# Kernel tuning notes

Hardware: AMD Instinct MI355X
Metric: run time of the kernel (lower is better)

Reference implementation:

```python
"""Hybrid causal decoder trunk: 4 interleaved layers.

Layer i uses token mixer (i mod 2):
  even layers: multi-head latent attention (low-rank q and kv compression, decoupled rotary key)
  odd layers:  dilated sliding-window attention, three head groups with (window, dilation)
               pairs (128,1), (512,4), (2048,16), merged per position by softmax denominators.
Every layer: x += mixer(rmsnorm(x)); x += conv_ffn(rmsnorm(x)). Final rmsnorm.

Inputs:  x (BATCH, SEQ, D_MODEL) float32, positions (BATCH, SEQ) int32, plus weights.
Output:  (BATCH, SEQ, D_MODEL).
"""
import jax, jax.numpy as jnp
from jax import lax

D_MODEL = 2048
BATCH = 4
SEQ = 4096
DEPTH = 4

N_MIXERS = 2
N_MLA_LAYERS = (DEPTH + N_MIXERS - 1) // N_MIXERS
N_DIL_LAYERS = DEPTH // N_MIXERS

ROPE_THETA = 500000.0
NORM_EPS = 1e-6
ATTN_BLOCK = 128

MLA_HEADS = 16
MLA_Q_RANK = 512
MLA_KV_RANK = 512
MLA_NOPE = 128
MLA_ROPE = 64
MLA_V = 128

DIL_GROUPS = ((128, 1), (512, 4), (2048, 16))
DIL_HEADS = 16
DIL_HEAD_DIM = 128
DIL_ROT = DIL_HEAD_DIM // 4

FFN_HIDDEN = 5632
CONV_WIDTH = 3


def rms_norm(x, g):
    xf = x.astype(jnp.float32)
    y = xf * lax.rsqrt(jnp.mean(xf * xf, axis=-1, keepdims=True) + NORM_EPS)
    return (y * g.astype(jnp.float32)).astype(x.dtype)


def rope(x, positions):
    r = x.shape[-1]
    inv_freq = ROPE_THETA ** (-jnp.arange(0, r, 2, dtype=jnp.float32) / r)
    ang = positions.astype(jnp.float32)[..., None] * inv_freq
    cos = jnp.cos(ang)[:, :, None, :]
    sin = jnp.sin(ang)[:, :, None, :]
    xf = x.astype(jnp.float32)
    x1, x2 = xf[..., : r // 2], xf[..., r // 2:]
    out = jnp.concatenate([x1 * cos - x2 * sin, x2 * cos + x1 * sin], axis=-1)
    return out.astype(x.dtype)


def partial_rope(x, positions):
    return jnp.concatenate([rope(x[..., :DIL_ROT], positions), x[..., DIL_ROT:]], axis=-1)


def dense_causal_attention(q, k, v, scale):
    B, S, H, Dk = q.shape
    nb = S // ATTN_BLOCK
    qb = q.reshape(B, nb, ATTN_BLOCK, H, Dk).transpose(1, 0, 2, 3, 4)
    k_idx = jnp.arange(S)
    starts = jnp.arange(nb) * ATTN_BLOCK

    def one_block(args):
        q_blk, start = args
        s = jnp.einsum('bqhd,bkhd->bhqk', q_blk, k, preferred_element_type=jnp.float32) * scale
        q_idx = start + jnp.arange(ATTN_BLOCK)
        mask = k_idx[None, :] <= q_idx[:, None]
        s = jnp.where(mask, s, -jnp.inf)
        p = jax.nn.softmax(s, axis=-1).astype(v.dtype)
        return jnp.einsum('bhqk,bkhd->bqhd', p, v)

    out = lax.map(one_block, (qb, starts))
    return out.transpose(1, 0, 2, 3, 4).reshape(B, S, H, v.shape[-1])


def mla_mixer(h, positions, wq_a, q_norm, wq_b, wkv_a, kv_norm, wkv_b, wo):
    B, S, _ = h.shape
    q = (rms_norm(h @ wq_a, q_norm) @ wq_b).reshape(B, S, MLA_HEADS, MLA_NOPE + MLA_ROPE)
    q_nope, q_pe = q[..., :MLA_NOPE], rope(q[..., MLA_NOPE:], positions)
    kv_a = h @ wkv_a
    c_kv = kv_a[..., :MLA_KV_RANK]
    k_pe = rope(kv_a[..., None, MLA_KV_RANK:], positions)
    kv = (rms_norm(c_kv, kv_norm) @ wkv_b).reshape(B, S, MLA_HEADS, MLA_NOPE + MLA_V)
    k_nope, v = kv[..., :MLA_NOPE], kv[..., MLA_NOPE:]
    q_full = jnp.concatenate([q_nope, q_pe], axis=-1)
    k_full = jnp.concatenate(
        [k_nope, jnp.broadcast_to(k_pe, (B, S, MLA_HEADS, MLA_ROPE))], axis=-1)
    o = dense_causal_attention(q_full, k_full, v, (MLA_NOPE + MLA_ROPE) ** -0.5)
    return o.reshape(B, S, MLA_HEADS * MLA_V) @ wo


def dilated_group_attention(q, k, v, window, dilation, scale):
    """Causal dilated window: query t attends to t, t-d, t-2d, ..., t-window.
    Keys are gathered by stride (residue classes mod d), then a banded block
    window of span window//d is applied inside each residue class.
    Returns output (B, S, H, hd) and log softmax denominator (B, S, H)."""
    B, S, H, hd = q.shape
    span = window // dilation
    L = S // dilation
    nb = -(-L // ATTN_BLOCK)
    Lp = nb * ATTN_BLOCK
    Q = ATTN_BLOCK

    def to_residue(t):
        t = t.reshape(B, L, dilation, H, hd).transpose(0, 2, 1, 3, 4).reshape(B * dilation, L, H, hd)
        t = jnp.pad(t, ((0, 0), (0, Lp - L), (0, 0), (0, 0)))
        return t.reshape(B * dilation, nb, Q, H, hd)

    def with_prev(t):
        prev = jnp.pad(t[:, :-1], ((0, 0), (1, 0), (0, 0), (0, 0), (0, 0)))
        return jnp.concatenate([prev, t], axis=2)

    qr = to_residue(q)
    kb = with_prev(to_residue(k))
    vb = with_prev(to_residue(v))
    s = jnp.einsum('nbqhd,nbkhd->nbhqk', qr, kb, preferred_element_type=jnp.float32) * scale
    qi = jnp.arange(Q)[:, None]
    ki = jnp.arange(2 * Q)[None, :]
    dist = qi + Q - ki
    band = (dist >= 0) & (dist <= span)
    has_prev = (jnp.arange(nb) > 0)[:, None, None] | (ki >= Q)[None]
    mask = band[None] & has_prev
    s = jnp.where(mask[None, :, None], s, -jnp.inf)
    lse = jax.nn.logsumexp(s, axis=-1)
    p = jnp.exp(s - lse[..., None]).astype(v.dtype)
    o = jnp.einsum('nbhqk,nbkhd->nbqhd', p, vb)
    o = o.reshape(B * dilation, Lp, H, hd)[:, :L]
    o = o.reshape(B, dilation, L, H, hd).transpose(0, 2, 1, 3, 4).reshape(B, S, H, hd)
    lse = lse.transpose(0, 1, 3, 2).reshape(B * dilation, Lp, H)[:, :L]
    lse = lse.reshape(B, dilation, L, H).transpose(0, 2, 1, 3).reshape(B, S, H)
    return o, lse


def dilated_mixer(h, positions, w_in, wo):
    B, S, _ = h.shape
    G = len(DIL_GROUPS)
    qkv = (h @ w_in).reshape(B, S, G, 3, DIL_HEADS, DIL_HEAD_DIM)
    outs, lses = [], []
    for g, (window, dilation) in enumerate(DIL_GROUPS):
        q = partial_rope(qkv[:, :, g, 0], positions)
        k = partial_rope(qkv[:, :, g, 1], positions)
        v = qkv[:, :, g, 2]
        o, l = dilated_group_attention(q, k, v, window, dilation, DIL_HEAD_DIM ** -0.5)
        outs.append(o)
        lses.append(l)
    alpha = jax.nn.softmax(jnp.stack(lses), axis=0)
    o = jnp.einsum('gbsh,gbshd->bshd', alpha, jnp.stack(outs).astype(jnp.float32)).astype(h.dtype)
    return o.reshape(B, S, DIL_HEADS * DIL_HEAD_DIM) @ wo


def conv_ffn(h, w_up, conv_w, conv_b, w_down):
    S = h.shape[1]
    u = h @ w_up
    up = jnp.pad(u, ((0, 0), (CONV_WIDTH - 1, 0), (0, 0)))
    c = conv_b + up[:, 0:S] * conv_w[0]
    for j in range(1, CONV_WIDTH):
        c = c + up[:, j:j + S] * conv_w[j]
    gate, val = c[..., :FFN_HIDDEN], c[..., FFN_HIDDEN:]
    return (jax.nn.silu(gate) * val) @ w_down


def setup_inputs(seed: int = 0) -> dict:
    key = jax.random.key(seed)
    ks = iter(jax.random.split(key, 32))

    def w(shape, fan_in):
        return jax.random.normal(next(ks), shape, jnp.float32) * fan_in ** -0.5

    def gain(shape):
        return 1.0 + 0.01 * jax.random.normal(next(ks), shape, jnp.float32)

    NA, ND = N_MLA_LAYERS, N_DIL_LAYERS
    G = len(DIL_GROUPS)
    return {
        "x": jax.random.normal(next(ks), (BATCH, SEQ, D_MODEL), jnp.float32),
        "positions": jnp.broadcast_to(jnp.arange(SEQ, dtype=jnp.int32), (BATCH, SEQ)),
        "attn_norm": gain((DEPTH, D_MODEL)),
        "ffn_norm": gain((DEPTH, D_MODEL)),
        "final_norm": gain((D_MODEL,)),
        "mla_wq_a": w((NA, D_MODEL, MLA_Q_RANK), D_MODEL),
        "mla_q_norm": gain((NA, MLA_Q_RANK)),
        "mla_wq_b": w((NA, MLA_Q_RANK, MLA_HEADS * (MLA_NOPE + MLA_ROPE)), MLA_Q_RANK),
        "mla_wkv_a": w((NA, D_MODEL, MLA_KV_RANK + MLA_ROPE), D_MODEL),
        "mla_kv_norm": gain((NA, MLA_KV_RANK)),
        "mla_wkv_b": w((NA, MLA_KV_RANK, MLA_HEADS * (MLA_NOPE + MLA_V)), MLA_KV_RANK),
        "mla_wo": w((NA, MLA_HEADS * MLA_V, D_MODEL), MLA_HEADS * MLA_V),
        "dil_w_in": w((ND, D_MODEL, G * 3 * DIL_HEADS * DIL_HEAD_DIM), D_MODEL),
        "dil_wo": w((ND, DIL_HEADS * DIL_HEAD_DIM, D_MODEL), DIL_HEADS * DIL_HEAD_DIM),
        "ffn_w_up": w((DEPTH, D_MODEL, 2 * FFN_HIDDEN), D_MODEL),
        "ffn_conv_w": w((DEPTH, CONV_WIDTH, 2 * FFN_HIDDEN), CONV_WIDTH),
        "ffn_conv_b": 0.01 * jax.random.normal(next(ks), (DEPTH, 2 * FFN_HIDDEN), jnp.float32),
        "ffn_w_down": w((DEPTH, FFN_HIDDEN, D_MODEL), FFN_HIDDEN),
    }


def reference(x, positions, attn_norm, ffn_norm, final_norm,
              mla_wq_a, mla_q_norm, mla_wq_b, mla_wkv_a, mla_kv_norm, mla_wkv_b, mla_wo,
              dil_w_in, dil_wo,
              ffn_w_up, ffn_conv_w, ffn_conv_b, ffn_w_down):
    for i in range(DEPTH):
        h = rms_norm(x, attn_norm[i])
        j = i // N_MIXERS
        if i % N_MIXERS == 0:
            x = x + mla_mixer(h, positions, mla_wq_a[j], mla_q_norm[j], mla_wq_b[j],
                              mla_wkv_a[j], mla_kv_norm[j], mla_wkv_b[j], mla_wo[j])
        else:
            x = x + dilated_mixer(h, positions, dil_w_in[j], dil_wo[j])
        h = rms_norm(x, ffn_norm[i])
        x = x + conv_ffn(h, ffn_w_up[i], ffn_conv_w[i], ffn_conv_b[i], ffn_w_down[i])
    return rms_norm(x, final_norm)
```

## Files before the change

kernel.hip:

```cpp
#include <hip/hip_runtime.h>
#include <cstdio>
#include <cstdint>
namespace pg8 {
#define PG8_LAS __attribute__((address_space(3)))
typedef unsigned short bf16_t;
typedef short bf16x8 __attribute__((ext_vector_type(8)));
typedef float f32x4 __attribute__((ext_vector_type(4)));
typedef unsigned u32x4 __attribute__((ext_vector_type(4)));
constexpr int BM = 256, BK = 64, HALF = 128, HTB = HALF * BK * 2  , STAGE_BYTES = 8 * HTB, NXCD = 8, WGM = 8;

__host__ __device__ __forceinline__ int lds_byte(int r, int c) { const int st = (r >> 4) * 2 + (c >> 5), rr = r & 15, cc = c & 31, ob = rr * 64 + cc * 2; return st * 1024 + (ob ^ (((ob >> 9) & 1) << 5)); }
__host__ __device__ __forceinline__ void stage_rc(int b, int& R, int& C) { const int st = b / 1024, sb = b % 1024, swz = sb ^ (((sb >> 9) & 1) << 5); R = (st >> 1) * 16 + swz / 64; C = (st & 1) * 32 + (swz % 64) / 2; }
__host__ __device__ __forceinline__ int perm32(int rho) { const int n = rho >> 4, i = rho & 15; return 8 * (i >> 2) + 4 * n + (i & 3); }

struct Unit { int pm, pn; };
struct Gemm { const bf16_t* A; const bf16_t* Bt; int M, N, K; };

struct StaticOrder {
    int nM, nN, nwg, G, c;
    __host__ __device__ void init(int M, int N, int G_, int c_) { nM = M / BM; nN = N / BM; nwg = nM * nN; G = G_; c = c_; }
    __host__ __device__ __forceinline__ bool next(int i, Unit& u) const {
        const long L = (long)i * G + c; if (L >= nwg) return false;
        int wgid = (int)L; { const int q = nwg / NXCD, r = nwg % NXCD, xcd = wgid % NXCD, off = wgid / NXCD; wgid = (xcd < r ? xcd * (q + 1) : r * (q + 1) + (xcd - r) * q) + off; }
        const int nig = WGM * nN, gid = wgid / nig, fm = gid * WGM, gsz = (nM - fm) < WGM ? (nM - fm) : WGM;
// ... 37 lines not shown
            for (int m = 0; m < 4; ++m) { const size_t off = (size_t)(row0 + ai * HALF + m * 16) * ldc + col0;
#pragma unroll
                for (int bj = 0; bj < 2; ++bj)
#pragma unroll
                    for (int n = 0; n < 2; ++n) bs[m][bj][n] = *(const f32x4*)(base + off + bj * HALF + n * 16); }
#pragma unroll
            for (int m = 0; m < 4; ++m) { const size_t off = (size_t)(row0 + ai * HALF + m * 16) * ldc + col0;
#pragma unroll
                for (int bj = 0; bj < 2; ++bj)
#pragma unroll
                    for (int n = 0; n < 2; ++n) *(f32x4*)(out + off + bj * HALF + n * 16) = bs[m][bj][n] + acc[ai][bj][m][n]; }
            asm volatile("" ::: "memory"); }
    }
};

#define PG8_DPP(old_, src_, ctrl_) __uint_as_float((unsigned)__builtin_amdgcn_update_dpp((int)__float_as_uint(old_), (int)__float_as_uint(src_), (ctrl_), 0xF, 0xF, false))
struct EpiUpConv {
    static constexpr bool PERM = true, AFTER_DRAIN = false;
    bf16_t* ACT; float* HALO; float* FIX; const float* cw; const float* cb;
    PG8_LAS float* xh; PG8_LAS float* cwl;
    PG8_NOPRE
    __device__ __forceinline__ void operator()(const f32x4 (&acc)[2][2][4][2], const Unit& u, int wr, int wc, int fr_, int fq_, int ui) const {
        int fr = fr_, fq = fq_; asm volatile("" : "+v"(fr), "+v"(fq));
        const int ch0 = 128 * u.pn + 32 * wc + 8 * fq;
        f32x4 wv = {0.f, 0.f, 0.f, 0.f};
        if (wr == 0) { const int lane = fq * 16 + fr; wv = *(const f32x4*)((wc < 3 ? cw + (size_t)wc * 11264 : cb) + (lane < 32 ? 128 * u.pn + lane * 4 : 5632 + 128 * u.pn + (lane - 32) * 4)); }
        if (fr >= 14) {
#pragma unroll
            for (int ai = 0; ai < 2; ++ai) if (ai == 0 || wr == 0) { PG8_LAS float* b = xh + ((((ai == 0 ? wr : 2) * 4 + wc) * 2 + (fr - 14)) * 4 + fq) * 16;
#pragma unroll
                for (int bj = 0; bj < 2; ++bj)
#pragma unroll
                    for (int n = 0; n < 2; ++n) *(PG8_LAS f32x4*)(b + (bj * 2 + n) * 4) = acc[ai][bj][3][n]; }
            if (wr == 1) { float* hp = HALO + ((size_t)u.pm * 2 + (fr - 14)) * 11264 + ch0;
#pragma unroll
                for (int bj = 0; bj < 2; ++bj)
#pragma unroll
                    for (int n = 0; n < 2; ++n) *(f32x4*)(hp + bj * 5632 + n * 4) = acc[1][bj][3][n]; }
// ... 32 lines not shown
                    } else {
                        f32x4 a;
#pragma unroll
                        for (int k = 0; k < 4; ++k) { const float g = c[0][k]; a[k] = g * __builtin_amdgcn_rcpf(1.0f + __builtin_amdgcn_exp2f(-1.4426950408889634f * g)) * c[1][k]; }
                        u32x2 w; w.x = cvt_pk_bf16(a[0], a[1]); w.y = cvt_pk_bf16(a[2], a[3]);
                        *(u32x2*)(ACT + (size_t)row * 5632 + ch0 + n * 4) = w;
                    }
                    asm volatile("" ::: "memory"); __builtin_amdgcn_sched_barrier(0);
                }
        }
    }
};
struct EpiKpe {
    PG8_NOPRE
    static constexpr bool PERM = true, AFTER_DRAIN = false;
    bf16_t* KPE; const float* cosT; const float* sinT;
    __device__ __forceinline__ void operator()(const f32x4 (&acc)[2][2][4][2], const Unit& u, int wr, int wc, int fr, int fq, int ui) const {
        if (wc != 0) return;
        const int row0 = u.pm * BM + wr * 64 + fr, i0 = 8 * fq;
#pragma unroll
        for (int ai = 0; ai < 2; ++ai)
#pragma unroll
            for (int m = 0; m < 4; ++m) { const int row = row0 + ai * HALF + m * 16;
                const f32x4 c0 = *(const f32x4*)(cosT + (size_t)row * 32 + i0), c1 = *(const f32x4*)(cosT + (size_t)row * 32 + i0 + 4);
                const f32x4 s0 = *(const f32x4*)(sinT + (size_t)row * 32 + i0), s1 = *(const f32x4*)(sinT + (size_t)row * 32 + i0 + 4);
                const f32x4 x1a = acc[ai][0][m][0], x1b = acc[ai][0][m][1], x2a = acc[ai][1][m][0], x2b = acc[ai][1][m][1];
                const f32x4 y1a = x1a * c0 - x2a * s0, y1b = x1b * c1 - x2b * s1, y2a = x2a * c0 + x1a * s0, y2b = x2b * c1 + x1b * s1;
                bf16_t* dst = KPE + (size_t)row * 64 + i0;
                *(u32x4*)dst = pack8bf(y1a, y1b); *(u32x4*)(dst + 32) = pack8bf(y2a, y2b); }
    }
};
struct OneUnit { int pm, pn;
    __device__ __forceinline__ bool next(int i, Unit& u) const { if (i) return false; u.pm = pm; u.pn = pn; return true; }
    __device__ __forceinline__ void a_ready(const Unit&) const {}
    __device__ __forceinline__ void done(const Unit&) const {}
};
struct EpiKvMla {
    PG8_NOPRE
    static constexpr bool PERM = true, AFTER_DRAIN = false;
    bf16_t* KH; bf16_t* VH;
    __device__ __forceinline__ void operator()(const f32x4 (&acc)[2][2][4][2], const Unit& u, int wr, int wc, int fr, int fq, int ui) const {
// ... 26 lines not shown
            for (int ai = 0; ai < 2; ++ai)
#pragma unroll
                for (int m = 0; m < 4; ++m) { const int row = row0 + ai * HALF + m * 16;
                    const f32x4 c0 = *(const f32x4*)(cosT + (size_t)row * 32 + i0), c1 = *(const f32x4*)(cosT + (size_t)row * 32 + i0 + 4);
                    const f32x4 s0 = *(const f32x4*)(sinT + (size_t)row * 32 + i0), s1 = *(const f32x4*)(sinT + (size_t)row * 32 + i0 + 4);
                    const f32x4 x1a = acc[ai][0][m][0], x1b = acc[ai][0][m][1], x2a = acc[ai][1][m][0], x2b = acc[ai][1][m][1];
                    const f32x4 y1a = x1a * c0 - x2a * s0, y1b = x1b * c1 - x2b * s1, y2a = x2a * c0 + x1a * s0, y2b = x2b * c1 + x1b * s1;
                    bf16_t* dst = Q + (size_t)row * 3072 + 2048 + head * 64 + i0;
                    *(u32x4*)dst = pack8bf(y1a, y1b); *(u32x4*)(dst + 32) = pack8bf(y2a, y2b); }
        }
    }
};
struct EpiQkvDil {
    PG8_NOPRE
    static constexpr bool PERM = true, AFTER_DRAIN = false;
    bf16_t* O; const float* cosT; const float* sinT;
    __device__ __forceinline__ void operator()(const f32x4 (&acc)[2][2][4][2], const Unit& u, int wr, int wc, int fr, int fq, int ui) const {
        const int row0 = u.pm * BM + wr * 64 + fr;
        const int g = u.pn / 24, rem = u.pn - g * 24, t = rem >> 3, T = rem & 7, sh = 2 * g;
        const size_t plane = ((size_t)(g * 3 + t) * 16 + 2 * T) * 4;
        if (t == 2 || wc != 0) {
            const int dim0 = wc * 32 + 8 * fq;
#pragma unroll
            for (int ai = 0; ai < 2; ++ai)
#pragma unroll
                for (int m = 0; m < 4; ++m) { const int row = row0 + ai * HALF + m * 16, b = row >> 12, s = row & 4095, sp = ((s & ((1 << sh) - 1)) << (12 - sh)) + (s >> sh);
#pragma unroll
                    for (int bj = 0; bj < 2; ++bj) *(u32x4*)(O + ((plane + bj * 4 + b) * 4096 + sp) * 128 + dim0) = pack8bf(acc[ai][bj][m][0], acc[ai][bj][m][1]); }
        } else {
            const int hh = fq >> 1, i0 = 8 * (fq & 1);
#pragma unroll
            for (int ai = 0; ai < 2; ++ai)
#pragma unroll
                for (int m = 0; m < 4; ++m) { const int row = row0 + ai * HALF + m * 16, b = row >> 12, s = row & 4095, sp = ((s & ((1 << sh) - 1)) << (12 - sh)) + (s >> sh);
                    const f32x4 c0 = *(const f32x4*)(cosT + (size_t)row * 16 + i0), c1 = *(const f32x4*)(cosT + (size_t)row * 16 + i0 + 4);
                    const f32x4 s0 = *(const f32x4*)(sinT + (size_t)row * 16 + i0), s1 = *(const f32x4*)(sinT + (size_t)row * 16 + i0 + 4);
                    const f32x4 x1a = acc[ai][0][m][0], x1b = acc[ai][0][m][1], x2a = acc[ai][1][m][0], x2b = acc[ai][1][m][1];
                    const f32x4 y1a = x1a * c0 - x2a * s0, y1b = x1b * c1 - x2b * s1, y2a = x2a * c0 + x1a * s0, y2b = x2b * c1 + x1b * s1;
                    bf16_t* dst = O + ((plane + hh * 4 + b) * 4096 + sp) * 128 + i0;
                    *(u32x4*)dst = pack8bf(y1a, y1b); *(u32x4*)(dst + 16) = pack8bf(y2a, y2b); }
        }
    }
};

template <class Epi, class Sched, bool ALIGN_EPI = false, bool SP2 = false, int EPI_REP = 1>
__device__ __forceinline__ void gemm_phase(PG8_LAS unsigned char* lds, const Gemm g, const Sched& S, const Epi& E) {
    int tid_ = threadIdx.x; asm volatile("" : "+v"(tid_));
    const int tid = tid_, wid = __builtin_amdgcn_readfirstlane(tid >> 6), lane = tid & 63, wr = wid >> 2, wc = wid & 3, fr = lane & 15, fq = lane >> 4;
    const int K = g.K, nt = K / BK;
    unsigned voffA[2], voffB[2];
#pragma unroll
    for (int i = 0; i < 2; ++i) { int R, C; stage_rc(tid * 16 + i * 8192, R, C); const int Rb = Epi::PERM ? ((R & ~31) + perm32(R & 31)) : R;
// ... 335 lines not shown
constexpr int NQKVA = 1280;
constexpr int NQB = 3072, NKVB = 4096, NDIL = 18432, FF = 5632, NUP = 2 * FF;
constexpr float EPS = 1e-6f;
constexpr size_t MiB = (size_t)1 << 20;
constexpr size_t WS_CTL = 0, CTL_ZERO_BYTES = 64 * 1024;
constexpr size_t WS_COSM = 1 * MiB, WS_SINM = 3 * MiB, WS_COSD = 5 * MiB, WS_SIND = 6 * MiB;
constexpr size_t WS_WMLA = 8 * MiB, WMLA_STRIDE = 20 * MiB, WMLA_QKVA = 0, WMLA_QB = 5 * MiB, WMLA_KVB = 8 * MiB, WMLA_WO = 12 * MiB;
constexpr size_t WS_WDIL = WS_WMLA + 2 * WMLA_STRIDE, WDIL_STRIDE = 80 * MiB, WDIL_IN = 0, WDIL_WO = 72 * MiB;
constexpr size_t WS_WFFN = WS_WDIL + 2 * WDIL_STRIDE, WFFN_STRIDE = 66 * MiB, WFFN_UP = 0, WFFN_DOWN = 44 * MiB;
constexpr size_t WS_H = WS_WFFN + 4 * WFFN_STRIDE;
constexpr size_t WS_S = WS_H + 64 * MiB;
constexpr size_t S_QKVA = 0, S_QN = 80 * MiB, S_CKVN = 96 * MiB, S_KPE = 112 * MiB, S_Q = 114 * MiB, S_KV = 210 * MiB, S_AO_MLA = 338 * MiB;
constexpr size_t S_QKV = 0, S_OG = 576 * MiB, S_LSE = 768 * MiB, S_AO_DIL = 771 * MiB;
constexpr size_t S_U = 0, S_ACT = 352 * MiB;
constexpr size_t WS_HALO = WS_S + 835 * MiB, WS_FIX = WS_HALO + 6 * MiB;
constexpr size_t WS_END = WS_FIX + 6 * MiB;
static_assert(WS_H == 472 * MiB && WS_END == 1383 * MiB, "d_ws map");
constexpr int CW_BAR = 4096;
constexpr int RING_OFF = 0, RING_BYTES = 131072, LDSCTL_OFF = RING_BYTES, MISC_OFF = LDSCTL_OFF + 320, XH_OFF = RING_BYTES + 1024  , CWL_OFF = XH_OFF + 6144  , LDS_BYTES = 163840;
static_assert(CWL_OFF + 8192 <= LDS_BYTES, "LDS map");
static_assert(att::LDS_BYTES <= RING_BYTES && pg8::STAGE_BYTES <= RING_BYTES, "LDS map");

#define GAS __attribute__((address_space(1)))
#define LAS __attribute__((address_space(3)))
typedef unsigned short bf16;
typedef unsigned v4u __attribute__((ext_vector_type(4)));
typedef unsigned v2u __attribute__((ext_vector_type(2)));
typedef float f32x4 __attribute__((ext_vector_type(4)));
typedef GAS unsigned gu32;
#define RLX_AGENT __ATOMIC_RELAXED, __HIP_MEMORY_SCOPE_AGENT
#define LDS_WAIT() asm volatile("s_waitcnt lgkmcnt(0)" ::: "memory")
__device__ __forceinline__ unsigned pk2(float lo, float hi) { return pg8::cvt_pk_bf16(lo, hi); }
__device__ __forceinline__ float bf_lo(unsigned w) { return __uint_as_float(w << 16); }
__device__ __forceinline__ float bf_hi(unsigned w) { return __uint_as_float(w & 0xffff0000u); }
// ... 176 lines not shown
        if (r < 2 * I4) { const int l = r / I4; p0_transpose_item<0>((const float*)karg(11) + (size_t)l * DM * DM, DM, DM, (bf16*)(ws + WS_WMLA + l * WMLA_STRIDE + WMLA_WO), 0, scr, r - l * I4, lane); continue; } r -= 2 * I4;
        if (r < 2 * I3) { const int l = r / I3; p0_transpose_item<0>((const float*)karg(10) + (size_t)l * 512 * NKVB, 512, NKVB, (bf16*)(ws + WS_WMLA + l * WMLA_STRIDE + WMLA_KVB), 0, scr, r - l * I3, lane); continue; } r -= 2 * I3;
        if (r < 2 * I2) { const int l = r / I2; p0_transpose_item<1>((const float*)karg(7) + (size_t)l * 512 * NQB, 512, NQB, (bf16*)(ws + WS_WMLA + l * WMLA_STRIDE + WMLA_QB), 0, scr, r - l * I2, lane); continue; } r -= 2 * I2;
        if (r < 2 * I1) { const int l = r / I1; p0_transpose_item<3>((const float*)karg(8) + (size_t)l * DM * 576, DM, 576, (bf16*)(ws + WS_WMLA + l * WMLA_STRIDE + WMLA_QKVA), 512, scr, r - l * I1, lane); continue; } r -= 2 * I1;
        { const int l = r / I0; p0_transpose_item<0>((const float*)karg(5) + (size_t)l * DM * 512, DM, 512, (bf16*)(ws + WS_WMLA + l * WMLA_STRIDE + WMLA_QKVA), 0, scr, r - l * I0, lane); }
    }
    const int gt = F.vcu * (NWAVES * 64) + tid, NGT = F.G * NWAVES * 64;
    for (int i = gt; i < 2 * 192 * DM / 8; i += NGT) { const int l = i / (192 * DM / 8), e = i - l * (192 * DM / 8), rr = e / (DM / 8), cc = e - rr * (DM / 8), row = rr < 96 ? 1056 + rr : 1184 + (rr - 96);
        *((GAS v4u*)(ws + WS_WMLA + l * WMLA_STRIDE + WMLA_QKVA + (size_t)row * DM * 2) + cc) = (v4u){0u, 0u, 0u, 0u}; }
    const int* pos = (const int*)karg(1);
    for (int i = gt; i < M * 32; i += NGT) { const int row = i >> 5, k = i & 31;
        const double rev = (double)pos[row] * kRopeRev[k]; const float fr = (float)(rev - __builtin_rint(rev));
        const float c = __builtin_amdgcn_cosf(fr), s = __builtin_amdgcn_sinf(fr);
        ((float*)(ws + WS_COSM))[i] = c; ((float*)(ws + WS_SINM))[i] = s;
        if ((k & 1) == 0) { ((float*)(ws + WS_COSD))[row * 16 + (k >> 1)] = c; ((float*)(ws + WS_SIND))[row * 16 + (k >> 1)] = s; } }
    norm_rows_bf16(F, (const float*)karg(0), (const float*)karg(2), (bf16*)(ws + WS_H));
}

__device__ __forceinline__ void mla_mid(Frame& F, int j) {
    LANE_IDS();
    const int gw = ((int)blockIdx.x - 64) * NWAVES + wave, NGW = (F.G - 64) * NWAVES;
    unsigned char* ws = F.wsb;
    const float* qkva = (const float*)(ws + WS_S + S_QKVA);
    bf16* QN = (bf16*)(ws + WS_S + S_QN); bf16* CK = (bf16*)(ws + WS_S + S_CKVN);
    const float* gq = (const float*)karg(6) + j * 512; const float* gk = (const float*)karg(9) + j * 512;
    f32x4 g1[2], g2[2];
#pragma unroll
    for (int t = 0; t < 2; ++t) { g1[t] = *(const f32x4*)(gq + 4 * lane + 256 * t); g2[t] = *(const f32x4*)(gk + 4 * lane + 256 * t); }
    for (int m = gw; m < M; m += NGW) {
        const float* row = qkva + (size_t)m * NQKVA;
        f32x4 a[2], c[2];
// ... 37 lines not shown
    const float* HALO = (const float*)(ws + WS_HALO); const float* FIX = (const float*)(ws + WS_FIX); bf16* ACT = (bf16*)(ws + WS_S + S_ACT);
    const float* cw = (const float*)karg(15) + (size_t)layer * 3 * NUP;
    for (int idx = tid; idx < 2 * (FF / 8); idx += NWAVES * 64) { const int rs = idx / (FF / 8), ch = (idx - rs * (FF / 8)) * 8;
        float o[8];
#pragma unroll
        for (int e = 0; e < 8; e += 4) {
            f32x4 cg = *(const GAS f32x4*)(FIX + ((size_t)pm * 2 + rs) * NUP + ch + e), cv = *(const GAS f32x4*)(FIX + ((size_t)pm * 2 + rs) * NUP + FF + ch + e);
            const f32x4 u1g = *(const GAS f32x4*)(HALO + ((size_t)(pm - 1) * 2 + 1) * NUP + ch + e), u1v = *(const GAS f32x4*)(HALO + ((size_t)(pm - 1) * 2 + 1) * NUP + FF + ch + e);
            const f32x4 u2g = *(const GAS f32x4*)(HALO + ((size_t)(pm - 1) * 2 + 0) * NUP + ch + e), u2v = *(const GAS f32x4*)(HALO + ((size_t)(pm - 1) * 2 + 0) * NUP + FF + ch + e);
            const f32x4 w0g = *(const f32x4*)(cw + ch + e), w0v = *(const f32x4*)(cw + FF + ch + e), w1g = *(const f32x4*)(cw + NUP + ch + e), w1v = *(const f32x4*)(cw + NUP + FF + ch + e);
            if (rs == 0) { cg = cg + w1g * u1g + w0g * u2g; cv = cv + w1v * u1v + w0v * u2v; } else { cg = cg + w0g * u1g; cv = cv + w0v * u1v; }
#pragma unroll
            for (int k = 0; k < 4; ++k) o[e + k] = cg[k] * __builtin_amdgcn_rcpf(1.0f + __builtin_amdgcn_exp2f(-1.4426950408889634f * cg[k])) * cv[k]; }
        v4u w; w.x = pk2(o[0], o[1]); w.y = pk2(o[2], o[3]); w.z = pk2(o[4], o[5]); w.w = pk2(o[6], o[7]);
        *(GAS v4u*)(ACT + ((size_t)pm * 256 + rs) * FF + ch) = w; }
}

struct MlaRef {
    const bf16* Q; const bf16* KV; const bf16* KPE; bf16* AO; int vcu;
    __device__ __forceinline__ att::BlockRef operator()(int i) const {
        const int I = vcu + 256 * (i >> 1), bh = I >> 3, x = I & 7, qb = (i & 1) ? 15 - x : x, b = bh >> 4, h = bh & 15;
        const size_t row0 = (size_t)b * SEQ + (size_t)qb * 256;
        att::BlockRef r; r.Q = Q + row0 * NQB + h * 128; r.Qpe = Q + row0 * NQB + 2048 + h * 64;
        r.K = KV + (size_t)bh * SEQ * 128; r.V = r.K + (size_t)M * DM; r.Kpe = KPE + (size_t)b * SEQ * 64;
        r.O = AO + row0 * DM + h * 128; r.Lse = nullptr; r.P0 = qb * 256; return r;
    }
};
struct DilRef {
    const bf16* QKV; bf16* OG; float* LSE; int vcu, g;
    __device__ __forceinline__ att::BlockRef operator()(int i) const {
// ... 35 lines not shown
    __syncthreads();
    XcdBarrier bar = xcd_barrier_post((unsigned*)(F.ctl + CW_BAR), F.MISC + 8);
#define GRID_BAR() xcd_barrier(bar)
    typedef pg8::StaticOrder SO;
#define GEMMR(EpiT, Aptr, Bptr, N_, K_, Eobj, REP_) do { pg8::Gemm g_{(const bf16*)(Aptr), (const bf16*)(Bptr), M, (N_), (K_)}; SO S_; S_.init(M, (N_), F.G, (int)blockIdx.x); \
        pg8::gemm_phase<EpiT, SO, true, true, REP_>(F.lds + RING_OFF, g_, S_, (Eobj)); } while (0)
#define GEMM(EpiT, Aptr, Bptr, N_, K_, Eobj) GEMMR(EpiT, Aptr, Bptr, N_, K_, Eobj, 1)

    bf16* H = (bf16*)(ws + WS_H);
    const float* cosM = (const float*)(ws + WS_COSM); const float* sinM = (const float*)(ws + WS_SINM);
    const float* cosD = (const float*)(ws + WS_COSD); const float* sinD = (const float*)(ws + WS_SIND);

    p0_prologue(F);
    GRID_BAR();

    for (int j = 0; j < 2; ++j) {
        {
            RELAUNDER();
            const unsigned char* wl = ws + WS_WMLA + j * WMLA_STRIDE;
            float* QKVA = (float*)(ws + WS_S + S_QKVA); bf16* QN = (bf16*)(ws + WS_S + S_QN); bf16* CK = (bf16*)(ws + WS_S + S_CKVN); bf16* KPE = (bf16*)(ws + WS_S + S_KPE);
            bf16* Q = (bf16*)(ws + WS_S + S_Q); bf16* KV = (bf16*)(ws + WS_S + S_KV); bf16* AO = (bf16*)(ws + WS_S + S_AO_MLA);
            if (j > 0) {
            norm_rows_bf16(F, F.out, (const float*)karg(2) + (2 * j) * DM, H); GRID_BAR(); }
            { pg8::EpiF32Store E{QKVA, NQKVA}; GEMM(pg8::EpiF32Store, H, wl + WMLA_QKVA, 1024, DM, E); }
            GRID_BAR();
            if (blockIdx.x < 64) {
                pg8::Gemm g_{(const bf16*)H, (const bf16*)(wl + WMLA_QKVA), M, NQKVA, DM}; pg8::OneUnit S_{(int)blockIdx.x, 4}; pg8::EpiKpe E{KPE, cosM, sinM};
                pg8::gemm_phase<pg8::EpiKpe, pg8::OneUnit, true, true>(F.lds + RING_OFF, g_, S_, E);
            } else mla_mid(F, j);
            GRID_BAR();
            { pg8::EpiQMla E{Q, cosM, sinM}; GEMM(pg8::EpiQMla, QN, wl + WMLA_QB, NQB, 512, E); }
            { pg8::EpiKvMla E{KV, KV + (size_t)M * DM}; GEMM(pg8::EpiKvMla, CK, wl + WMLA_KVB, NKVB, 512, E); }
            GRID_BAR();
            RELAUNDER();
            { att::Prm P{NQB, 128, DM, NQB, 64, 0, SEQ, SEQ, 0.07216878364870322f};
              MlaRef R{Q, KV, KPE, AO, F.vcu};
              attn_run<true, false, false, false>((char*)lds + RING_OFF, P, 4, R);
            }
            GRID_BAR();
            { pg8::EpiRes E{j == 0 ? (const float*)karg(0) : (const float*)F.out, F.out, DM}; GEMM(pg8::EpiRes, AO, wl + WMLA_WO, DM, DM, E); }
            GRID_BAR();
        }
        {
            RELAUNDER();
            const int layer = 2 * j; const unsigned char* wl = ws + WS_WFFN + layer * WFFN_STRIDE;
            bf16* ACT = (bf16*)(ws + WS_S + S_ACT);

            norm_rows_bf16(F, F.out, (const float*)karg(3) + layer * DM, H); GRID_BAR();
            { pg8::EpiUpConv E{ACT, (float*)(ws + WS_HALO), (float*)(ws + WS_FIX), (const float*)karg(15) + (size_t)layer * 3 * NUP, (const float*)karg(16) + (size_t)layer * NUP,
                               (PG8_LAS float*)(F.lds + XH_OFF), (PG8_LAS float*)(F.lds + CWL_OFF)};
              GEMM(pg8::EpiUpConv, H, wl + WFFN_UP, NUP, DM, E);
            }
            GRID_BAR();
            { SO S_; S_.init(M, DM, F.G, (int)blockIdx.x); pg8::Unit u_; for (int i = 0; S_.next(i, u_); ++i) ffn_fixup(F, layer, u_.pm);
              asm volatile("s_waitcnt vmcnt(0)" ::: "memory"); __syncthreads(); }
            { pg8::EpiRes E{F.out, F.out, DM}; GEMM(pg8::EpiRes, ACT, wl + WFFN_DOWN, DM, FF, E); }
            GRID_BAR();
        }
        {
            RELAUNDER();
            const unsigned char* wl = ws + WS_WDIL + j * WDIL_STRIDE;
            bf16* QKV = (bf16*)(ws + WS_S + S_QKV); bf16* OG = (bf16*)(ws + WS_S + S_OG); float* LSE = (float*)(ws + WS_S + S_LSE); bf16* AO = (bf16*)(ws + WS_S + S_AO_DIL);

            norm_rows_bf16(F, F.out, (const float*)karg(2) + (2 * j + 1) * DM, H); GRID_BAR();
            { pg8::EpiQkvDil E{QKV, cosD, sinD}; GEMM(pg8::EpiQkvDil, H, wl + WDIL_IN, NDIL, DM, E);
            }
            GRID_BAR();
#pragma unroll 1
            for (int g = 0; g < 3; ++g) { const int d = 1 << (2 * g);
              att::Prm P{128, 128, 128, 0, 0, 1, SEQ / d, 129, 0.08838834764831845f};
              DilRef R{QKV, OG, LSE, F.vcu, g};
              attn_run<false, true, true, true>((char*)lds + RING_OFF, P, 4, R);
            }
            GRID_BAR();
            dil_merge(F);
            GRID_BAR();
            { pg8::EpiRes E{F.out, F.out, DM}; GEMM(pg8::EpiRes, AO, wl + WDIL_WO, DM, DM, E); }
            GRID_BAR();
        }
        {
            RELAUNDER();
            const int layer = 2 * j + 1; const unsigned char* wl = ws + WS_WFFN + layer * WFFN_STRIDE;
            bf16* ACT = (bf16*)(ws + WS_S + S_ACT);

            norm_rows_bf16(F, F.out, (const float*)karg(3) + layer * DM, H); GRID_BAR();
            { pg8::EpiUpConv E{ACT, (float*)(ws + WS_HALO), (float*)(ws + WS_FIX), (const float*)karg(15) + (size_t)layer * 3 * NUP, (const float*)karg(16) + (size_t)layer * NUP,
                               (PG8_LAS float*)(F.lds + XH_OFF), (PG8_LAS float*)(F.lds + CWL_OFF)};
              GEMM(pg8::EpiUpConv, H, wl + WFFN_UP, NUP, DM, E);
            }
            GRID_BAR();
            { SO S_; S_.init(M, DM, F.G, (int)blockIdx.x); pg8::Unit u_; for (int i = 0; S_.next(i, u_); ++i) ffn_fixup(F, layer, u_.pm);
              asm volatile("s_waitcnt vmcnt(0)" ::: "memory"); __syncthreads(); }
            { pg8::EpiRes E{F.out, F.out, DM}; GEMM(pg8::EpiRes, ACT, wl + WFFN_DOWN, DM, FF, E); }
            GRID_BAR();
        }
    }
    RELAUNDER();
    norm_rows_f32_inplace(F, F.out, (const float*)karg(4));
#undef ws
#undef RELAUNDER
#undef GEMM
#undef GEMMR
#undef GRID_BAR
}

extern "C" void kernel_launch(void* const* d_in, const int* in_sizes, int n_in, void* d_out, int out_size, void* d_ws, size_t ws_size, hipStream_t stream) {
    static int grid = 0;
    if (grid == 0) {
        if (n_in != 18 || in_sizes[0] != M * DM || out_size != M * DM || ws_size < WS_END) {
            fprintf(stderr, "kernel_launch: shape / workspace mismatch (n_in %d, in0 %d, out %d, ws %zu, need %zu); nothing launched\n", n_in, n_in > 0 ? in_sizes[0] : -1, out_size, ws_size, (size_t)WS_END); grid = -1; return; }
        int dev = 0, cus = 0, per_cu = 0;
        if (hipGetDevice(&dev) != hipSuccess || hipDeviceGetAttribute(&cus, hipDeviceAttributeMultiprocessorCount, dev) != hipSuccess) { grid = -1; return; }
        if (hipFuncSetAttribute((const void*)fwd_kernel, hipFuncAttributeMaxDynamicSharedMemorySize, LDS_BYTES) != hipSuccess) { fprintf(stderr, "kernel_launch: hipFuncSetAttribute failed\n"); grid = -1; return; }
// ... 13 lines not shown
```

Measured before the change: 9.395 ms.

## Fuse RMSNorm into residual GEMM epilogues with deferred per-row scaling

Removes the standalone norm_rows passes and their grid barriers. Each residual GEMM epilogue now writes the updated residual and a gain-scaled bf16 copy, plus per-tile partial sums of squares. The next GEMM builds a per-row rsqrt table in LDS and applies it to its accumulators in the epilogue. This saves a full read/write pass over the activations and one grid barrier per sublayer, at the cost of extra epilogue work, partial-sum workspace, and a small change in rounding order.

```diff
diff --git a/kernel.hip b/kernel.hip
--- a/kernel.hip
+++ b/kernel.hip
@@ -75,14 +75,84 @@
     }
 };
 
+__device__ __forceinline__ float sum_fq(float v) {
+    v += __uint_as_float((unsigned)__builtin_amdgcn_ds_swizzle((int)__float_as_uint(v), ((0x10 << 10) | 0x1f)));
+    auto rr = __builtin_amdgcn_permlane32_swap(__float_as_uint(v), __float_as_uint(v), false, false);
+    return __uint_as_float(rr[0]) + __uint_as_float(rr[1]);
+}
+__device__ __forceinline__ float sq4(const f32x4 a) { return (a[0] * a[0] + a[1] * a[1]) + (a[2] * a[2] + a[3] * a[3]); }
+__device__ __forceinline__ void load_rs(float (&r)[2][4], const PG8_LAS float* rsl, int wr, int fr) {
+#pragma unroll
+    for (int ai = 0; ai < 2; ++ai)
+#pragma unroll
+        for (int m = 0; m < 4; ++m) r[ai][m] = rsl[ai * HALF + wr * 64 + m * 16 + fr]; }
+struct EpiResN {
+    PG8_NOPRE
+    static constexpr bool PERM = true, AFTER_DRAIN = false;
+    const float* base; float* out; bf16_t* xb; const float* gain; float* ps; int ldc;
+    __device__ __forceinline__ void operator()(const f32x4 (&acc)[2][2][4][2], const Unit& u, int wr, int wc, int fr, int fq, int ui) const {
+        const int row0 = u.pm * BM + wr * 64 + fr, col0 = u.pn * BM + wc * 32 + 8 * fq;
+        f32x4 g[2][2];
+#pragma unroll
+        for (int bj = 0; bj < 2; ++bj)
+#pragma unroll
+            for (int n = 0; n < 2; ++n) g[bj][n] = *(const f32x4*)(gain + col0 + bj * HALF + n * 4);
+#pragma unroll
+        for (int ai = 0; ai < 2; ++ai) {
+            f32x4 bs[4][2][2];
+#pragma unroll
+            for (int m = 0; m < 4; ++m) { const size_t off = (size_t)(row0 + ai * HALF + m * 16) * ldc + col0;
+#pragma unroll
+                for (int bj = 0; bj < 2; ++bj)
+#pragma unroll
+                    for (int n = 0; n < 2; ++n) bs[m][bj][n] = *(const f32x4*)(base + off + bj * HALF + n * 4); }
+#pragma unroll
+            for (int m = 0; m < 4; ++m) { const int row = row0 + ai * HALF + m * 16; const size_t off = (size_t)row * ldc + col0; float q = 0.f;
+#pragma unroll
+                for (int bj = 0; bj < 2; ++bj) { const f32x4 o0 = bs[m][bj][0] + acc[ai][bj][m][0], o1 = bs[m][bj][1] + acc[ai][bj][m][1]; q += sq4(o0) + sq4(o1);
+                    *(f32x4*)(out + off + bj * HALF) = o0; *(f32x4*)(out + off + bj * HALF + 4) = o1;
+                    *(u32x4*)(xb + off + bj * HALF) = pack8bf(o0 * g[bj][0], o1 * g[bj][1]); }
+                q = sum_fq(q);
+                if (fq == 0) ps[(size_t)row * 32 + u.pn * 4 + wc] = q; }
+            asm volatile("" ::: "memory"); }
+    }
+};
+struct EpiF32Scaled {
+    PG8_NOPRE
+    static constexpr bool PERM = false, AFTER_DRAIN = false;
+    float* C; int ldc; const PG8_LAS float* rsl;
+    __device__ __forceinline__ void operator()(const f32x4 (&acc)[2][2][4][2], const Unit& u, int wr, int wc, int fr, int fq, int ui) const {
+        const int row0 = u.pm * BM + wr * 64 + fr, col0 = u.pn * BM + wc * 32 + 4 * fq;
+        float r[2][4]; load_rs(r, rsl, wr, fr);
+#pragma unroll
+        for (int ai = 0; ai < 2; ++ai)
+#pragma unroll
+            for (int m = 0; m < 4; ++m) { float* rowp = C + (size_t)(row0 + ai * HALF + m * 16) * ldc + col0;
+#pragma unroll
+                for (int bj = 0; bj < 2; ++bj)
+#pragma unroll
+                    for (int n = 0; n < 2; ++n) *(f32x4*)(rowp + bj * HALF + n * 16) = acc[ai][bj][m][n] * r[ai][m]; }
+    }
+};
+
 #define PG8_DPP(old_, src_, ctrl_) __uint_as_float((unsigned)__builtin_amdgcn_update_dpp((int)__float_as_uint(old_), (int)__float_as_uint(src_), (ctrl_), 0xF, 0xF, false))
 struct EpiUpConv {
     static constexpr bool PERM = true, AFTER_DRAIN = false;
     bf16_t* ACT; float* HALO; float* FIX; const float* cw; const float* cb;
-    PG8_LAS float* xh; PG8_LAS float* cwl;
+    PG8_LAS float* xh; PG8_LAS float* cwl; const PG8_LAS float* rsl;
     PG8_NOPRE
-    __device__ __forceinline__ void operator()(const f32x4 (&acc)[2][2][4][2], const Unit& u, int wr, int wc, int fr_, int fq_, int ui) const {
+    __device__ __forceinline__ void operator()(const f32x4 (&acc_)[2][2][4][2], const Unit& u, int wr, int wc, int fr_, int fq_, int ui) const {
         int fr = fr_, fq = fq_; asm volatile("" : "+v"(fr), "+v"(fq));
+        f32x4 (&acc)[2][2][4][2] = const_cast<f32x4 (&)[2][2][4][2]>(acc_);
+        { float r[2][4]; load_rs(r, rsl, wr, fr);
+#pragma unroll
+          for (int ai = 0; ai < 2; ++ai)
+#pragma unroll
+            for (int bj = 0; bj < 2; ++bj)
+#pragma unroll
+                for (int m = 0; m < 4; ++m)
+#pragma unroll
+                    for (int n = 0; n < 2; ++n) acc[ai][bj][m][n] = acc[ai][bj][m][n] * r[ai][m]; }
         const int ch0 = 128 * u.pn + 32 * wc + 8 * fq;
         f32x4 wv = {0.f, 0.f, 0.f, 0.f};
         if (wr == 0) { const int lane = fq * 16 + fr; wv = *(const f32x4*)((wc < 3 ? cw + (size_t)wc * 11264 : cb) + (lane < 32 ? 128 * u.pn + lane * 4 : 5632 + 128 * u.pn + (lane - 32) * 4)); }
@@ -145,17 +215,18 @@
 struct EpiKpe {
     PG8_NOPRE
     static constexpr bool PERM = true, AFTER_DRAIN = false;
-    bf16_t* KPE; const float* cosT; const float* sinT;
+    bf16_t* KPE; const float* cosT; const float* sinT; const PG8_LAS float* rsl;
     __device__ __forceinline__ void operator()(const f32x4 (&acc)[2][2][4][2], const Unit& u, int wr, int wc, int fr, int fq, int ui) const {
         if (wc != 0) return;
         const int row0 = u.pm * BM + wr * 64 + fr, i0 = 8 * fq;
+        float r[2][4]; load_rs(r, rsl, wr, fr);
 #pragma unroll
         for (int ai = 0; ai < 2; ++ai)
 #pragma unroll
             for (int m = 0; m < 4; ++m) { const int row = row0 + ai * HALF + m * 16;
                 const f32x4 c0 = *(const f32x4*)(cosT + (size_t)row * 32 + i0), c1 = *(const f32x4*)(cosT + (size_t)row * 32 + i0 + 4);
                 const f32x4 s0 = *(const f32x4*)(sinT + (size_t)row * 32 + i0), s1 = *(const f32x4*)(sinT + (size_t)row * 32 + i0 + 4);
-                const f32x4 x1a = acc[ai][0][m][0], x1b = acc[ai][0][m][1], x2a = acc[ai][1][m][0], x2b = acc[ai][1][m][1];
+                const f32x4 x1a = acc[ai][0][m][0] * r[ai][m], x1b = acc[ai][0][m][1] * r[ai][m], x2a = acc[ai][1][m][0] * r[ai][m], x2b = acc[ai][1][m][1] * r[ai][m];
                 const f32x4 y1a = x1a * c0 - x2a * s0, y1b = x1b * c1 - x2b * s1, y2a = x2a * c0 + x1a * s0, y2b = x2b * c1 + x1b * s1;
                 bf16_t* dst = KPE + (size_t)row * 64 + i0;
                 *(u32x4*)dst = pack8bf(y1a, y1b); *(u32x4*)(dst + 32) = pack8bf(y2a, y2b); }
@@ -212,10 +283,11 @@
 struct EpiQkvDil {
     PG8_NOPRE
     static constexpr bool PERM = true, AFTER_DRAIN = false;
-    bf16_t* O; const float* cosT; const float* sinT;
+    bf16_t* O; const float* cosT; const float* sinT; const PG8_LAS float* rsl;
     __device__ __forceinline__ void operator()(const f32x4 (&acc)[2][2][4][2], const Unit& u, int wr, int wc, int fr, int fq, int ui) const {
         const int row0 = u.pm * BM + wr * 64 + fr;
         const int g = u.pn / 24, rem = u.pn - g * 24, t = rem >> 3, T = rem & 7, sh = 2 * g;
+        float r[2][4]; load_rs(r, rsl, wr, fr);
         const size_t plane = ((size_t)(g * 3 + t) * 16 + 2 * T) * 4;
         if (t == 2 || wc != 0) {
             const int dim0 = wc * 32 + 8 * fq;
@@ -224,7 +296,7 @@
 #pragma unroll
                 for (int m = 0; m < 4; ++m) { const int row = row0 + ai * HALF + m * 16, b = row >> 12, s = row & 4095, sp = ((s & ((1 << sh) - 1)) << (12 - sh)) + (s >> sh);
 #pragma unroll
-                    for (int bj = 0; bj < 2; ++bj) *(u32x4*)(O + ((plane + bj * 4 + b) * 4096 + sp) * 128 + dim0) = pack8bf(acc[ai][bj][m][0], acc[ai][bj][m][1]); }
+                    for (int bj = 0; bj < 2; ++bj) *(u32x4*)(O + ((plane + bj * 4 + b) * 4096 + sp) * 128 + dim0) = pack8bf(acc[ai][bj][m][0] * r[ai][m], acc[ai][bj][m][1] * r[ai][m]); }
         } else {
             const int hh = fq >> 1, i0 = 8 * (fq & 1);
 #pragma unroll
@@ -233,7 +305,7 @@
                 for (int m = 0; m < 4; ++m) { const int row = row0 + ai * HALF + m * 16, b = row >> 12, s = row & 4095, sp = ((s & ((1 << sh) - 1)) << (12 - sh)) + (s >> sh);
                     const f32x4 c0 = *(const f32x4*)(cosT + (size_t)row * 16 + i0), c1 = *(const f32x4*)(cosT + (size_t)row * 16 + i0 + 4);
                     const f32x4 s0 = *(const f32x4*)(sinT + (size_t)row * 16 + i0), s1 = *(const f32x4*)(sinT + (size_t)row * 16 + i0 + 4);
-                    const f32x4 x1a = acc[ai][0][m][0], x1b = acc[ai][0][m][1], x2a = acc[ai][1][m][0], x2b = acc[ai][1][m][1];
+                    const f32x4 x1a = acc[ai][0][m][0] * r[ai][m], x1b = acc[ai][0][m][1] * r[ai][m], x2a = acc[ai][1][m][0] * r[ai][m], x2b = acc[ai][1][m][1] * r[ai][m];
                     const f32x4 y1a = x1a * c0 - x2a * s0, y1b = x1b * c1 - x2b * s1, y2a = x2a * c0 + x1a * s0, y2b = x2b * c1 + x1b * s1;
                     bf16_t* dst = O + ((plane + hh * 4 + b) * 4096 + sp) * 128 + i0;
                     *(u32x4*)dst = pack8bf(y1a, y1b); *(u32x4*)(dst + 16) = pack8bf(y2a, y2b); }
@@ -599,10 +671,11 @@
 constexpr size_t S_QKV = 0, S_OG = 576 * MiB, S_LSE = 768 * MiB, S_AO_DIL = 771 * MiB;
 constexpr size_t S_U = 0, S_ACT = 352 * MiB;
 constexpr size_t WS_HALO = WS_S + 835 * MiB, WS_FIX = WS_HALO + 6 * MiB;
-constexpr size_t WS_END = WS_FIX + 6 * MiB;
-static_assert(WS_H == 472 * MiB && WS_END == 1383 * MiB, "d_ws map");
+constexpr size_t WS_PS = WS_FIX + 6 * MiB, PS_STRIDE = 2 * MiB;
+constexpr size_t WS_END = WS_PS + 8 * PS_STRIDE;
+static_assert(WS_H == 472 * MiB && WS_END == 1399 * MiB, "d_ws map");
 constexpr int CW_BAR = 4096;
-constexpr int RING_OFF = 0, RING_BYTES = 131072, LDSCTL_OFF = RING_BYTES, MISC_OFF = LDSCTL_OFF + 320, XH_OFF = RING_BYTES + 1024  , CWL_OFF = XH_OFF + 6144  , LDS_BYTES = 163840;
+constexpr int RING_OFF = 0, RING_BYTES = 131072, LDSCTL_OFF = RING_BYTES, MISC_OFF = LDSCTL_OFF + 320, XH_OFF = RING_BYTES + 1024  , CWL_OFF = XH_OFF + 6144  , RSL_OFF = CWL_OFF + 4096  , LDS_BYTES = 163840;
 static_assert(CWL_OFF + 8192 <= LDS_BYTES, "LDS map");
 static_assert(att::LDS_BYTES <= RING_BYTES && pg8::STAGE_BYTES <= RING_BYTES, "LDS map");
 
@@ -809,7 +882,19 @@
         const float c = __builtin_amdgcn_cosf(fr), s = __builtin_amdgcn_sinf(fr);
         ((float*)(ws + WS_COSM))[i] = c; ((float*)(ws + WS_SINM))[i] = s;
         if ((k & 1) == 0) { ((float*)(ws + WS_COSD))[row * 16 + (k >> 1)] = c; ((float*)(ws + WS_SIND))[row * 16 + (k >> 1)] = s; } }
-    norm_rows_bf16(F, (const float*)karg(0), (const float*)karg(2), (bf16*)(ws + WS_H));
+    { const int gwv = F.vcu * NWAVES + wave, NGWv = F.G * NWAVES; const float* x = (const float*)karg(0); const float* gain = (const float*)karg(2); bf16* XB = (bf16*)(ws + WS_H); float* ps0 = (float*)(ws + WS_PS);
+      f32x4 g[8];
+#pragma unroll
+      for (int j = 0; j < 8; ++j) g[j] = *(const f32x4*)(gain + 4 * lane + 256 * j);
+      for (int m = gwv; m < M; m += NGWv) {
+        const GAS f32x4* xr = (const GAS f32x4*)(x + (size_t)m * DM) + lane; f32x4 v[8]; float s = 0.f;
+#pragma unroll
+        for (int j = 0; j < 8; ++j) { v[j] = xr[64 * j]; s += dot4(v[j]); }
+        s = wave_sum(s);
+        GAS v2u* o8 = (GAS v2u*)(XB + (size_t)m * DM) + lane;
+#pragma unroll
+        for (int j = 0; j < 8; ++j) { const f32x4 y = v[j] * g[j]; v2u w; w.x = pk2(y.x, y.y); w.y = pk2(y.z, y.w); o8[64 * j] = w; }
+        if (lane < 32) ps0[(size_t)m * 32 + lane] = lane == 0 ? s : 0.f; } }
 }
 
 __device__ __forceinline__ void mla_mid(Frame& F, int j) {
@@ -877,6 +962,16 @@
             for (int k = 0; k < 4; ++k) o[e + k] = cg[k] * __builtin_amdgcn_rcpf(1.0f + __builtin_amdgcn_exp2f(-1.4426950408889634f * cg[k])) * cv[k]; }
         v4u w; w.x = pk2(o[0], o[1]); w.y = pk2(o[2], o[3]); w.z = pk2(o[4], o[5]); w.w = pk2(o[6], o[7]);
         *(GAS v4u*)(ACT + ((size_t)pm * 256 + rs) * FF + ch) = w; }
+}
+
+__device__ __forceinline__ void row_scale_table(Frame& F, const float* ps, int pm) {
+    LANE_IDS();
+    LAS float* rsl = (LAS float*)(F.lds + RSL_OFF);
+    if (tid < 256) { const GAS f32x4* p = (const GAS f32x4*)(ps + ((size_t)pm * 256 + tid) * 32); float s = 0.f;
+#pragma unroll
+        for (int i = 0; i < 8; ++i) { const f32x4 a = p[i]; s += (a.x + a.y) + (a.z + a.w); }
+        rsl[tid] = __builtin_amdgcn_rsqf(s * (1.0f / DM) + EPS); }
+    __syncthreads();
 }
 
 struct MlaRef {
@@ -942,18 +1037,21 @@
     p0_prologue(F);
     GRID_BAR();
 
+#define PSP(i) ((float*)(ws + WS_PS + (size_t)(i) * PS_STRIDE))
+    const PG8_LAS float* rsl = (const PG8_LAS float*)(F.lds + RSL_OFF);
+    const int my_pm = 8 * ((int)blockIdx.x & 7) + (((int)blockIdx.x >> 3) & 7);
     for (int j = 0; j < 2; ++j) {
         {
             RELAUNDER();
             const unsigned char* wl = ws + WS_WMLA + j * WMLA_STRIDE;
             float* QKVA = (float*)(ws + WS_S + S_QKVA); bf16* QN = (bf16*)(ws + WS_S + S_QN); bf16* CK = (bf16*)(ws + WS_S + S_CKVN); bf16* KPE = (bf16*)(ws + WS_S + S_KPE);
             bf16* Q = (bf16*)(ws + WS_S + S_Q); bf16* KV = (bf16*)(ws + WS_S + S_KV); bf16* AO = (bf16*)(ws + WS_S + S_AO_MLA);
-            if (j > 0) {
-            norm_rows_bf16(F, F.out, (const float*)karg(2) + (2 * j) * DM, H); GRID_BAR(); }
-            { pg8::EpiF32Store E{QKVA, NQKVA}; GEMM(pg8::EpiF32Store, H, wl + WMLA_QKVA, 1024, DM, E); }
+            row_scale_table(F, PSP(4 * j), my_pm);
+            { pg8::EpiF32Scaled E{QKVA, NQKVA, rsl}; GEMM(pg8::EpiF32Scaled, H, wl + WMLA_QKVA, 1024, DM, E); }
             GRID_BAR();
             if (blockIdx.x < 64) {
-                pg8::Gemm g_{(const bf16*)H, (const bf16*)(wl + WMLA_QKVA), M, NQKVA, DM}; pg8::OneUnit S_{(int)blockIdx.x, 4}; pg8::EpiKpe E{KPE, cosM, sinM};
+                row_scale_table(F, PSP(4 * j), (int)blockIdx.x);
+                pg8::Gemm g_{(const bf16*)H, (const bf16*)(wl + WMLA_QKVA), M, NQKVA, DM}; pg8::OneUnit S_{(int)blockIdx.x, 4}; pg8::EpiKpe E{KPE, cosM, sinM, rsl};
                 pg8::gemm_phase<pg8::EpiKpe, pg8::OneUnit, true, true>(F.lds + RING_OFF, g_, S_, E);
             } else mla_mid(F, j);
             GRID_BAR();
@@ -966,33 +1064,29 @@
               attn_run<true, false, false, false>((char*)lds + RING_OFF, P, 4, R);
             }
             GRID_BAR();
-            { pg8::EpiRes E{j == 0 ? (const float*)karg(0) : (const float*)F.out, F.out, DM}; GEMM(pg8::EpiRes, AO, wl + WMLA_WO, DM, DM, E); }
+            { pg8::EpiResN E{j == 0 ? (const float*)karg(0) : (const float*)F.out, F.out, H, (const float*)karg(3) + (2 * j) * DM, PSP(1 + 4 * j), DM}; GEMM(pg8::EpiResN, AO, wl + WMLA_WO, DM, DM, E); }
             GRID_BAR();
         }
         {
             RELAUNDER();
             const int layer = 2 * j; const unsigned char* wl = ws + WS_WFFN + layer * WFFN_STRIDE;
             bf16* ACT = (bf16*)(ws + WS_S + S_ACT);
-
-            norm_rows_bf16(F, F.out, (const float*)karg(3) + layer * DM, H); GRID_BAR();
+            row_scale_table(F, PSP(1 + 4 * j), my_pm);
             { pg8::EpiUpConv E{ACT, (float*)(ws + WS_HALO), (float*)(ws + WS_FIX), (const float*)karg(15) + (size_t)layer * 3 * NUP, (const float*)karg(16) + (size_t)layer * NUP,
-                               (PG8_LAS float*)(F.lds + XH_OFF), (PG8_LAS float*)(F.lds + CWL_OFF)};
-              GEMM(pg8::EpiUpConv, H, wl + WFFN_UP, NUP, DM, E);
-            }
+                               (PG8_LAS float*)(F.lds + XH_OFF), (PG8_LAS float*)(F.lds + CWL_OFF), rsl};
+              GEMM(pg8::EpiUpConv, H, wl + WFFN_UP, NUP, DM, E); }
             GRID_BAR();
             { SO S_; S_.init(M, DM, F.G, (int)blockIdx.x); pg8::Unit u_; for (int i = 0; S_.next(i, u_); ++i) ffn_fixup(F, layer, u_.pm);
               asm volatile("s_waitcnt vmcnt(0)" ::: "memory"); __syncthreads(); }
-            { pg8::EpiRes E{F.out, F.out, DM}; GEMM(pg8::EpiRes, ACT, wl + WFFN_DOWN, DM, FF, E); }
+            { pg8::EpiResN E{F.out, F.out, H, (const float*)karg(2) + (2 * j + 1) * DM, PSP(2 + 4 * j), DM}; GEMM(pg8::EpiResN, ACT, wl + WFFN_DOWN, DM, FF, E); }
             GRID_BAR();
         }
         {
             RELAUNDER();
             const unsigned char* wl = ws + WS_WDIL + j * WDIL_STRIDE;
             bf16* QKV = (bf16*)(ws + WS_S + S_QKV); bf16* OG = (bf16*)(ws + WS_S + S_OG); float* LSE = (float*)(ws + WS_S + S_LSE); bf16* AO = (bf16*)(ws + WS_S + S_AO_DIL);
-
-            norm_rows_bf16(F, F.out, (const float*)karg(2) + (2 * j + 1) * DM, H); GRID_BAR();
-            { pg8::EpiQkvDil E{QKV, cosD, sinD}; GEMM(pg8::EpiQkvDil, H, wl + WDIL_IN, NDIL, DM, E);
-            }
+            row_scale_table(F, PSP(2 + 4 * j), my_pm);
+            { pg8::EpiQkvDil E{QKV, cosD, sinD, rsl}; GEMM(pg8::EpiQkvDil, H, wl + WDIL_IN, NDIL, DM, E); }
             GRID_BAR();
 #pragma unroll 1
             for (int g = 0; g < 3; ++g) { const int d = 1 << (2 * g);
@@ -1003,28 +1097,28 @@
             GRID_BAR();
             dil_merge(F);
             GRID_BAR();
-            { pg8::EpiRes E{F.out, F.out, DM}; GEMM(pg8::EpiRes, AO, wl + WDIL_WO, DM, DM, E); }
+            { pg8::EpiResN E{F.out, F.out, H, (const float*)karg(3) + (2 * j + 1) * DM, PSP(3 + 4 * j), DM}; GEMM(pg8::EpiResN, AO, wl + WDIL_WO, DM, DM, E); }
             GRID_BAR();
         }
         {
             RELAUNDER();
             const int layer = 2 * j + 1; const unsigned char* wl = ws + WS_WFFN + layer * WFFN_STRIDE;
             bf16* ACT = (bf16*)(ws + WS_S + S_ACT);
-
-            norm_rows_bf16(F, F.out, (const float*)karg(3) + layer * DM, H); GRID_BAR();
+            row_scale_table(F, PSP(3 + 4 * j), my_pm);
             { pg8::EpiUpConv E{ACT, (float*)(ws + WS_HALO), (float*)(ws + WS_FIX), (const float*)karg(15) + (size_t)layer * 3 * NUP, (const float*)karg(16) + (size_t)layer * NUP,
-                               (PG8_LAS float*)(F.lds + XH_OFF), (PG8_LAS float*)(F.lds + CWL_OFF)};
-              GEMM(pg8::EpiUpConv, H, wl + WFFN_UP, NUP, DM, E);
-            }
+                               (PG8_LAS float*)(F.lds + XH_OFF), (PG8_LAS float*)(F.lds + CWL_OFF), rsl};
+              GEMM(pg8::EpiUpConv, H, wl + WFFN_UP, NUP, DM, E); }
             GRID_BAR();
             { SO S_; S_.init(M, DM, F.G, (int)blockIdx.x); pg8::Unit u_; for (int i = 0; S_.next(i, u_); ++i) ffn_fixup(F, layer, u_.pm);
               asm volatile("s_waitcnt vmcnt(0)" ::: "memory"); __syncthreads(); }
-            { pg8::EpiRes E{F.out, F.out, DM}; GEMM(pg8::EpiRes, ACT, wl + WFFN_DOWN, DM, FF, E); }
+            if (j == 0) { pg8::EpiResN E{F.out, F.out, H, (const float*)karg(2) + 2 * DM, PSP(4), DM}; GEMM(pg8::EpiResN, ACT, wl + WFFN_DOWN, DM, FF, E); }
+            else { pg8::EpiRes E{F.out, F.out, DM}; GEMM(pg8::EpiRes, ACT, wl + WFFN_DOWN, DM, FF, E); }
             GRID_BAR();
         }
     }
     RELAUNDER();
     norm_rows_f32_inplace(F, F.out, (const float*)karg(4));
+#undef PSP
 #undef ws
 #undef RELAUNDER
 #undef GEMM
```

New measurement: 9.390 ms. No clear change (-0.0%).
